# Kernel optimization log

Measured on AMD Instinct MI355X. Metric: run time of the kernel, lower is better.

The kernel has to match this reference:

```python
"""Hybrid decoder trunk: two layers of parallel head-group token mixing (Hymba style) plus a squared-ReLU MLP.

Each layer:
  h   = RMSNorm(x)
  P   = h @ w_in      single combined input projection; its columns are partitioned into
        [conv B | conv C | conv h | ret q | ret k | ret v | ret gate | mla c_q | mla c_kv | mla k_rope]
  A   = B * dwconv3(C * h_conv)                       short gated causal convolution, 256 channels
  Rt  = swish(g) * GroupRMS(chunkwise retention)      4 heads, per-head decay gamma_h
  M   = multi-head latent attention (low-rank q / kv, decoupled rotary key, QK-norm), 8 heads
  x   = x + concat(A, Rt, M) @ w_out                  single output projection
  x   = x + relu(RMSNorm(x) @ w_mlp_in)^2 @ w_mlp_out
16 learned meta tokens are prepended before layer 1 (positions 0..15) and dropped at the end.

Inputs:  x (BATCH, SEQ, D_MODEL) float32 and per-layer parameters stacked on a leading DEPTH axis.
Output:  (BATCH, SEQ, D_MODEL).
"""
import math
import jax, jax.numpy as jnp
from jax import lax

D_MODEL = 1024
BATCH = 32
SEQ = 2048
DEPTH = 2

N_META = 16
CHUNK = 128
Q_BLOCK = 128
CONV_W = 256
CONV_K = 3
RET_HEADS = 4
RET_DK = 64
RET_DV = 64
MLA_HEADS = 8
MLA_NOPE = 64
MLA_ROPE = 32
MLA_V = 64
MLA_QK = MLA_NOPE + MLA_ROPE
Q_LORA = 256
KV_LORA = 128
MIX_OUT = CONV_W + RET_HEADS * RET_DV + MLA_HEADS * MLA_V
D_FF = 4 * D_MODEL
ROPE_BASE = 10000.0
NORM_EPS = 1e-6
IN_SIZES = (CONV_W, CONV_W, CONV_W,
            RET_HEADS * RET_DK, RET_HEADS * RET_DK, RET_HEADS * RET_DV, RET_HEADS * RET_DV,
            Q_LORA, KV_LORA, MLA_ROPE)
D_IN = sum(IN_SIZES)


def rms_norm(x, g):
    xf = x.astype(jnp.float32)
    y = xf * lax.rsqrt(jnp.mean(jnp.square(xf), axis=-1, keepdims=True) + NORM_EPS)
    return (y * g.astype(jnp.float32)).astype(x.dtype)


def rope_tables(n_pos, dim, dtype):
    inv = 1.0 / (ROPE_BASE ** (jnp.arange(0, dim, 2, dtype=jnp.float32) / dim))
    ang = jnp.arange(n_pos, dtype=jnp.float32)[:, None] * inv[None, :]
    return jnp.cos(ang).astype(dtype), jnp.sin(ang).astype(dtype)


def apply_rope(x, cos, sin):
    x1, x2 = jnp.split(x, 2, axis=-1)
    c = cos[None, :, None, :]
    s = sin[None, :, None, :]
    return jnp.concatenate([x1 * c - x2 * s, x2 * c + x1 * s], axis=-1)


def causal_dwconv(u, w):
    return lax.conv_general_dilated(
        u, w[:, None, :].astype(u.dtype), window_strides=(1,), padding=[(CONV_K - 1, 0)],
        dimension_numbers=('NWC', 'WIO', 'NWC'), feature_group_count=u.shape[-1])


def chunkwise_retention(q, k, v):
    B, T, H, dk = q.shape
    dv = v.shape[-1]
    pad = CHUNK - N_META
    f32 = jnp.float32
    padw = ((0, 0), (pad, 0), (0, 0), (0, 0))
    qp = jnp.pad(q.astype(f32), padw)
    kp = jnp.pad(k.astype(f32), padw)
    vp = jnp.pad(v.astype(f32), padw)
    n = (T + pad) // CHUNK

    def to_chunks(a):
        return a.reshape(B, n, CHUNK, H, a.shape[-1]).transpose(1, 0, 3, 2, 4)

    log_g = jnp.log1p(-jnp.exp2(-5.0 - jnp.arange(H, dtype=f32)))
    idx = jnp.arange(CHUNK, dtype=f32)
    diff = idx[:, None] - idx[None, :]
    decay = jnp.where(diff >= 0, jnp.exp(jnp.maximum(diff, 0.0)[None] * log_g[:, None, None]), 0.0)
    xi = jnp.exp((idx[None, :] + 1.0) * log_g[:, None])[..., None]
    zeta = jnp.exp((CHUNK - 1.0 - idx[None, :]) * log_g[:, None])[..., None]
    chunk_decay = jnp.exp(CHUNK * log_g)[:, None, None]

    def step(state, xs):
        qc, kc, vc = xs
        scores = jnp.einsum('bhid,bhjd->bhij', qc, kc) * decay
        inner = jnp.einsum('bhij,bhje->bhie', scores, vc)
        cross = jnp.einsum('bhid,bhde->bhie', qc, state) * xi
        new_state = chunk_decay * state + jnp.einsum('bhjd,bhje->bhde', kc * zeta, vc)
        return new_state, inner + cross

    state0 = jnp.zeros((B, H, dk, dv), f32)
    _, out = lax.scan(step, state0, (to_chunks(qp), to_chunks(kp), to_chunks(vp)))
    out = out.transpose(1, 0, 3, 2, 4).reshape(B, n * CHUNK, H, dv)[:, pad:]
    return out.astype(q.dtype)


def block_causal_attention(q, k, v):
    T = q.shape[1]
    scale = 1.0 / math.sqrt(q.shape[-1])
    bounds = [(0, N_META)] + [(s, min(s + Q_BLOCK, T)) for s in range(N_META, T, Q_BLOCK)]
    outs = []
    for s, e in bounds:
        qb, kb, vb = q[:, s:e], k[:, :e], v[:, :e]
        logits = jnp.einsum('bqhd,bkhd->bhqk', qb, kb).astype(jnp.float32) * scale
        mask = jnp.arange(e)[None, :] <= jnp.arange(s, e)[:, None]
        p = jax.nn.softmax(jnp.where(mask, logits, -jnp.inf), axis=-1).astype(vb.dtype)
        outs.append(jnp.einsum('bhqk,bkhd->bqhd', p, vb))
    return jnp.concatenate(outs, axis=1)


def hybrid_layer(x, cos_r, sin_r, cos_m, sin_m, attn_norm_g, w_in, conv_w, ret_gn_g,
                 q_norm_g, w_uq, kv_norm_g, w_ukv, q_head_norm_g, k_head_norm_g, w_out,
                 mlp_norm_g, w_mlp_in, w_mlp_out):
    B, T, _ = x.shape
    h = rms_norm(x, attn_norm_g)
    proj = h @ w_in
    offs = []
    acc = 0
    for sz in IN_SIZES[:-1]:
        acc += sz
        offs.append(acc)
    cb, cc, ch, rq, rk, rv, rg, cq, ckv, kr = jnp.split(proj, offs, axis=-1)

    y_conv = cb * causal_dwconv(cc * ch, conv_w)

    q_r = apply_rope(rq.reshape(B, T, RET_HEADS, RET_DK), cos_r, sin_r)
    k_r = apply_rope(rk.reshape(B, T, RET_HEADS, RET_DK), cos_r, sin_r) * (RET_DK ** -0.5)
    v_r = rv.reshape(B, T, RET_HEADS, RET_DV)
    o_r = rms_norm(chunkwise_retention(q_r, k_r, v_r), ret_gn_g)
    y_ret = jax.nn.silu(rg) * o_r.reshape(B, T, RET_HEADS * RET_DV)

    q_m = (rms_norm(cq, q_norm_g) @ w_uq).reshape(B, T, MLA_HEADS, MLA_QK)
    kv = (rms_norm(ckv, kv_norm_g) @ w_ukv).reshape(B, T, MLA_HEADS, MLA_NOPE + MLA_V)
    k_nope, v_m = kv[..., :MLA_NOPE], kv[..., MLA_NOPE:]
    k_rope = jnp.broadcast_to(kr[:, :, None, :], (B, T, MLA_HEADS, MLA_ROPE))
    k_m = jnp.concatenate([k_nope, k_rope], axis=-1)
    q_m = rms_norm(q_m, q_head_norm_g)
    k_m = rms_norm(k_m, k_head_norm_g)
    q_m = jnp.concatenate([q_m[..., :MLA_NOPE], apply_rope(q_m[..., MLA_NOPE:], cos_m, sin_m)], axis=-1)
    k_m = jnp.concatenate([k_m[..., :MLA_NOPE], apply_rope(k_m[..., MLA_NOPE:], cos_m, sin_m)], axis=-1)
    y_mla = block_causal_attention(q_m, k_m, v_m).reshape(B, T, MLA_HEADS * MLA_V)

    x = x + jnp.concatenate([y_conv, y_ret, y_mla], axis=-1) @ w_out

    u = rms_norm(x, mlp_norm_g) @ w_mlp_in
    return x + jnp.square(jax.nn.relu(u)) @ w_mlp_out


def setup_inputs(seed: int = 0) -> dict:
    key = jax.random.key(seed)
    ks = jax.random.split(key, 16)
    nrm = jax.random.normal

    def gain(k, shape):
        return 1.0 + 0.02 * nrm(k, shape, jnp.float32)

    return {
        "x": nrm(ks[0], (BATCH, SEQ, D_MODEL), jnp.float32),
        "meta_tokens": nrm(ks[1], (N_META, D_MODEL), jnp.float32),
        "attn_norm_g": gain(ks[2], (DEPTH, D_MODEL)),
        "w_in": nrm(ks[3], (DEPTH, D_MODEL, D_IN), jnp.float32) * D_MODEL ** -0.5,
        "conv_w": nrm(ks[4], (DEPTH, CONV_K, CONV_W), jnp.float32) * CONV_K ** -0.5,
        "ret_gn_g": gain(ks[5], (DEPTH, RET_HEADS, RET_DV)),
        "q_norm_g": gain(ks[6], (DEPTH, Q_LORA)),
        "w_uq": nrm(ks[7], (DEPTH, Q_LORA, MLA_HEADS * MLA_QK), jnp.float32) * Q_LORA ** -0.5,
        "kv_norm_g": gain(ks[8], (DEPTH, KV_LORA)),
        "w_ukv": nrm(ks[9], (DEPTH, KV_LORA, MLA_HEADS * (MLA_NOPE + MLA_V)), jnp.float32) * KV_LORA ** -0.5,
        "q_head_norm_g": gain(ks[10], (DEPTH, MLA_QK)),
        "k_head_norm_g": gain(ks[11], (DEPTH, MLA_QK)),
        "w_out": nrm(ks[12], (DEPTH, MIX_OUT, D_MODEL), jnp.float32) * MIX_OUT ** -0.5,
        "mlp_norm_g": gain(ks[13], (DEPTH, D_MODEL)),
        "w_mlp_in": nrm(ks[14], (DEPTH, D_MODEL, D_FF), jnp.float32) * D_MODEL ** -0.5,
        "w_mlp_out": nrm(ks[15], (DEPTH, D_FF, D_MODEL), jnp.float32) * D_FF ** -0.5,
    }


def reference(x, meta_tokens, attn_norm_g, w_in, conv_w, ret_gn_g, q_norm_g, w_uq, kv_norm_g,
              w_ukv, q_head_norm_g, k_head_norm_g, w_out, mlp_norm_g, w_mlp_in, w_mlp_out):
    B = x.shape[0]
    meta = jnp.broadcast_to(meta_tokens.astype(x.dtype)[None], (B, N_META, D_MODEL))
    h = jnp.concatenate([meta, x], axis=1)
    T = h.shape[1]
    cos_r, sin_r = rope_tables(T, RET_DK, h.dtype)
    cos_m, sin_m = rope_tables(T, MLA_ROPE, h.dtype)
    for l in range(DEPTH):
        h = hybrid_layer(h, cos_r, sin_r, cos_m, sin_m, attn_norm_g[l], w_in[l], conv_w[l],
                         ret_gn_g[l], q_norm_g[l], w_uq[l], kv_norm_g[l], w_ukv[l],
                         q_head_norm_g[l], k_head_norm_g[l], w_out[l], mlp_norm_g[l],
                         w_mlp_in[l], w_mlp_out[l])
    return h[:, N_META:]
```

## Files before the change

### kernel.hip

```cpp
#include <hip/hip_runtime.h>
#include <hip/hip_cooperative_groups.h>
#include <cstdio>
#include <cstdint>
#include <cmath>
namespace cg = cooperative_groups;
#ifndef MK_MULTI
#define MK_MULTI 0
#endif
namespace pg8 {
#define PG8_LAS __attribute__((address_space(3)))
typedef unsigned short bf16_t;
typedef short bf16x8 __attribute__((ext_vector_type(8)));
typedef float f32x4 __attribute__((ext_vector_type(4)));
typedef unsigned u32x4 __attribute__((ext_vector_type(4)));
typedef unsigned u32x2 __attribute__((ext_vector_type(2)));
constexpr int BM = 256, BK = 64, HALF = 128, HTB = HALF * BK * 2  , STAGE_BYTES = 8 * HTB, NXCD = 8, WGM = 8;

__host__ __device__ __forceinline__ int lds_byte(int r, int c) { const int st = (r >> 4) * 2 + (c >> 5), rr = r & 15, cc = c & 31, ob = rr * 64 + cc * 2; return st * 1024 + (ob ^ (((ob >> 9) & 1) << 5)); }
__host__ __device__ __forceinline__ void stage_rc(int b, int& R, int& C) { const int st = b / 1024, sb = b % 1024, swz = sb ^ (((sb >> 9) & 1) << 5); R = (st >> 1) * 16 + swz / 64; C = (st & 1) * 32 + (swz % 64) / 2; }
__host__ __device__ __forceinline__ int perm32(int rho) { const int n = rho >> 4, i = rho & 15; return 8 * (i >> 2) + 4 * n + (i & 3); }

__device__ __forceinline__ int lane_asm() { int l; asm volatile("v_mbcnt_lo_u32_b32 %0, -1, 0\n\tv_mbcnt_hi_u32_b32 %0, -1, %0" : "=v"(l)); return l; }
__device__ __forceinline__ int opaque_tid() { int t = threadIdx.x; asm volatile("" : "+v"(t)); return t; }
struct Unit { int pm, pn; };
// ... 230 lines not shown
__device__ __forceinline__ unsigned f2bf(float f) { unsigned u = __builtin_bit_cast(unsigned, f); return (u + 0x7fffu + ((u >> 16) & 1u)) >> 16; }
__device__ __forceinline__ unsigned pk2(float lo, float hi) { return f2bf(lo) | (f2bf(hi) << 16); }
__device__ __forceinline__ float bflo(unsigned w) { return __uint_as_float(w << 16); }
__device__ __forceinline__ float bfhi(unsigned w) { return __uint_as_float(w & 0xffff0000u); }
__device__ __forceinline__ float bf1(bf16 h) { return __uint_as_float((unsigned)h << 16); }
__device__ __forceinline__ float dpp_add(float v, int ctrl_b1, int ctrl_4e, int ctrl_hm, int ctrl_m) { return v; }
__device__ __forceinline__ float wave_sum(float v) {
    v += __int_as_float(__builtin_amdgcn_update_dpp(0, __float_as_int(v), 0xB1, 0xF, 0xF, false));
    v += __int_as_float(__builtin_amdgcn_update_dpp(0, __float_as_int(v), 0x4E, 0xF, 0xF, false));
    v += __int_as_float(__builtin_amdgcn_update_dpp(0, __float_as_int(v), 0x141, 0xF, 0xF, false));
    v += __int_as_float(__builtin_amdgcn_update_dpp(0, __float_as_int(v), 0x140, 0xF, 0xF, false));
    return pg8::fq_sum(v);
}

namespace att {
typedef float f32x2_t __attribute__((ext_vector_type(2))); typedef __bf16 bf16x2_t __attribute__((ext_vector_type(2)));
__device__ __forceinline__ unsigned cvtpk(float lo, float hi) { f32x2_t v = {lo, hi}; bf16x2_t b = __builtin_convertvector(v, bf16x2_t); return __builtin_bit_cast(unsigned, b); }
constexpr int VP = 144;
__device__ __forceinline__ float xhalf_max(float v) { auto rr = __builtin_amdgcn_permlane32_swap(__float_as_uint(v), __float_as_uint(v), false, false); return fmaxf(__uint_as_float(rr[0]), __uint_as_float(rr[1])); }
__device__ __forceinline__ float xhalf_sum(float v) { auto rr = __builtin_amdgcn_permlane32_swap(__float_as_uint(v), __float_as_uint(v), false, false); return __uint_as_float(rr[0]) + __uint_as_float(rr[1]); }
template <int DQK, bool SM>
__device__ __forceinline__ void unit(LAS unsigned char* lds, const bf16* Q, int ldq, const bf16* K, int ldk, const bf16* V, int ldv, bf16* O, int ldo,
                                     const bf16* G, int ldg, const float* gain, float lg2, int b, int q0, int qend, const int tid_in, const float* sqa, const float* qgain, const f32x2* mtab) {
    constexpr int KP = DQK * 2 + 16, CH = DQK / 8, ND = DQK / 16, KB = 64 * KP, VB = 64 * VP, SB = KB + VB;
    int tid_o = tid_in + pg8::lane_asm();
    const int tid = tid_o, lane = tid & 63, wid = __builtin_amdgcn_readfirstlane(tid >> 6), r32 = lane & 31, hi = lane >> 5;
    const int q0w = q0 + 32 * wid, tq = q0w + r32;
    const bool wact = q0w < qend;
    bf16x8 qr[ND];
    const int qrow = rowof(b, tq < TT ? tq : TT - 1);
    { const bf16* qp = Q + (size_t)qrow * ldq + 8 * hi;
#pragma unroll
      for (int d0 = 0; d0 < ND; ++d0) qr[d0] = *(const bf16x8*)(qp + 16 * d0); }
    if (SM) {
        const int tpos = tq < TT ? tq : TT - 1;
        float ss = 0.f;
#pragma unroll
        for (int d0 = 0; d0 < ND; ++d0) { const u32x4 w = __builtin_bit_cast(u32x4, qr[d0]);
#pragma unroll
            for (int e = 0; e < 4; ++e) { const float a0 = bflo(w[e]), a1 = bfhi(w[e]); ss += a0 * a0 + a1 * a1; } }
        ss = xhalf_sum(ss);
        const float rs = QSCALE / sqrtf(ss * (1.f / 96.f) + EPS);
#pragma unroll
        for (int d0 = 0; d0 < 4; ++d0) { const u32x4 w = __builtin_bit_cast(u32x4, qr[d0]); const f32x4 g0 = *(const f32x4*)(qgain + 16 * d0 + 8 * hi), g1 = *(const f32x4*)(qgain + 16 * d0 + 8 * hi + 4); u32x4 o;
            o[0] = cvtpk(bflo(w[0]) * rs * g0[0], bfhi(w[0]) * rs * g0[1]); o[1] = cvtpk(bflo(w[1]) * rs * g0[2], bfhi(w[1]) * rs * g0[3]);
            o[2] = cvtpk(bflo(w[2]) * rs * g1[0], bfhi(w[2]) * rs * g1[1]); o[3] = cvtpk(bflo(w[3]) * rs * g1[2], bfhi(w[3]) * rs * g1[3]);
            qr[d0] = __builtin_bit_cast(bf16x8, o); }
        { const u32x4 w1 = __builtin_bit_cast(u32x4, qr[4]), w2 = __builtin_bit_cast(u32x4, qr[5]); const f32x4* cs = (const f32x4*)(mtab + tpos * 16 + 8 * hi);
          const float* ga = qgain + 64 + 8 * hi; const float* gb = qgain + 80 + 8 * hi; u32x4 o1, o2;
#pragma unroll
          for (int e = 0; e < 4; ++e) { const f32x4 c4 = cs[e];
              const float a0 = bflo(w1[e]) * rs * ga[2 * e], a1 = bfhi(w1[e]) * rs * ga[2 * e + 1], b0 = bflo(w2[e]) * rs * gb[2 * e], b1 = bfhi(w2[e]) * rs * gb[2 * e + 1];
              o1[e] = cvtpk(a0 * c4.x - b0 * c4.y, a1 * c4.z - b1 * c4.w); o2[e] = cvtpk(b0 * c4.x + a0 * c4.y, b1 * c4.z + a1 * c4.w); }
          qr[4] = __builtin_bit_cast(bf16x8, o1); qr[5] = __builtin_bit_cast(bf16x8, o2); }
    }
    const int ntiles = (qend - 1) / 64 + 1;
    const int nw = wact ? ((q0w + 31) / 64 + 1 < ntiles ? (q0w + 31) / 64 + 1 : ntiles) : 0;
    const int nfull = (q0w + 1) / 64;
    const int kkey0 = tid / CH, kch0 = tid % CH; constexpr bool has2 = 64 * CH > 512;
    const int kc1 = 512 + (tid >> 1), kkey1 = kc1 / CH, kch1 = kc1 % CH, khalf = tid & 1;
    const int vkey = tid & 63, vch = tid >> 6;
    const int pr32 = (r32 & 0x13) | ((r32 & 4) << 1) | ((r32 & 8) >> 1);
    const int koff = pr32 * KP + 16 * hi, voff = KB + r32 * VP + 16 * hi;
    u32x4 kreg0A, kreg0B, vregA, vregB; u32x2 kreg1A, kreg1B;
#define ATT_LOADK(j, S) do { int r0_ = 64 * (j) + kkey0; r0_ = r0_ < TT ? r0_ : TT - 1; kreg0##S = *(const u32x4*)(K + (size_t)rowof(b, r0_) * ldk + 8 * kch0); \
        if (has2) { int r1_ = 64 * (j) + kkey1; r1_ = r1_ < TT ? r1_ : TT - 1; kreg1##S = *(const u32x2*)(K + (size_t)rowof(b, r1_) * ldk + 8 * kch1 + 4 * khalf); } } while (0)
#define ATT_LOADV(j, S) do { int rv_ = 64 * (j) + vkey; rv_ = rv_ < TT ? rv_ : TT - 1; vreg##S = *(const u32x4*)(V + (size_t)rowof(b, rv_) * ldv + 8 * vch); } while (0)
#define ATT_STOREK(so, S) do { *(LAS u32x4*)(lds + (so) + kkey0 * KP + 16 * kch0) = kreg0##S; if (has2) *(LAS u32x2*)(lds + (so) + kkey1 * KP + 16 * kch1 + 8 * khalf) = kreg1##S; } while (0)
#define ATT_STOREV(so, S) do { LAS unsigned char* vd_ = lds + (so) + KB + (8 * vch) * VP + 2 * vkey; \
        _Pragma("unroll") for (int i_ = 0; i_ < 8; ++i_) { const unsigned w_ = vreg##S[i_ >> 1]; *(LAS unsigned short*)(vd_ + i_ * VP) = (unsigned short)((i_ & 1) ? (w_ >> 16) : (w_ & 0xffffu)); } } while (0)
#define ATT_KREAD(so) do { const LAS unsigned char* kb_ = lds + (so) + koff; \
        _Pragma("unroll") for (int d0 = 0; d0 < ND; ++d0) { kf0[d0] = *(const LAS bf16x8*)(kb_ + 32 * d0); kf1[d0] = *(const LAS bf16x8*)(kb_ + 32 * KP + 32 * d0); } } while (0)
#define ATT_VREAD(so) do { const LAS unsigned char* vb_ = lds + (so) + voff; \
        _Pragma("unroll") for (int ks = 0; ks < 4; ++ks) { vf0[ks] = *(const LAS bf16x8*)(vb_ + 32 * ks); vf1[ks] = *(const LAS bf16x8*)(vb_ + 32 * VP + 32 * ks); } } while (0)
#define ATT_QKM(S0, S1) do { \
        _Pragma("unroll") for (int r_ = 0; r_ < 16; ++r_) { S0[r_] = 0.f; S1[r_] = 0.f; } \
        _Pragma("unroll") for (int d0 = 0; d0 < ND; ++d0) { \
            S0 = __builtin_amdgcn_mfma_f32_32x32x16_bf16(kf0[d0], qr[d0], S0, 0, 0, 0); S1 = __builtin_amdgcn_mfma_f32_32x32x16_bf16(kf1[d0], qr[d0], S1, 0, 0, 0); } } while (0)
#define ATT_QKI(S0, S1, so) do { const LAS unsigned char* kb_ = lds + (so) + koff; \
        _Pragma("unroll") for (int r_ = 0; r_ < 16; ++r_) { S0[r_] = 0.f; S1[r_] = 0.f; } \
        _Pragma("unroll") for (int d0 = 0; d0 < ND; ++d0) { const bf16x8 k0_ = *(const LAS bf16x8*)(kb_ + 32 * d0), k1_ = *(const LAS bf16x8*)(kb_ + 32 * KP + 32 * d0); \
            S0 = __builtin_amdgcn_mfma_f32_32x32x16_bf16(k0_, qr[d0], S0, 0, 0, 0); S1 = __builtin_amdgcn_mfma_f32_32x32x16_bf16(k1_, qr[d0], S1, 0, 0, 0); } } while (0)
#define ATT_TILE(j, so, MASK, VPRE) do { const int kbase_ = 64 * (j) + 8 * hi; \
        if (SM) { \
            if (MASK) { _Pragma("unroll") for (int r = 0; r < 16; ++r) { const int kk = kbase_ + 16 * (r >> 3) + (r & 7); if (kk > tq) s0[r] = -INFINITY; if (kk + 32 > tq) s1[r] = -INFINITY; } } \
            float mx = fmaxf(s0[0], s1[0]); \
            _Pragma("unroll") for (int r = 1; r < 16; ++r) mx = fmaxf(mx, fmaxf(s0[r], s1[r])); \
            mx = xhalf_max(mx); \
            const float mn = fmaxf(m_run, mx), alpha = __builtin_amdgcn_exp2f(m_run - mn); m_run = mn; \
            float ps = 0.f; \
            _Pragma("unroll") for (int r = 0; r < 16; ++r) { s0[r] = __builtin_amdgcn_exp2f(s0[r] - mn); s1[r] = __builtin_amdgcn_exp2f(s1[r] - mn); ps += s0[r] + s1[r]; } \
            l_run = l_run * alpha + ps; \
            _Pragma("unroll") for (int r = 0; r < 16; ++r) { o0[r] *= alpha; o1[r] *= alpha; } \
        } else { \
            const float rf0 = __builtin_amdgcn_exp2f(lg2 * (float)(tq - kbase_)), rf1 = rf0 * c32; \
            _Pragma("unroll") for (int r = 0; r < 16; ++r) { s0[r] = (s0[r] * cfac[r]) * rf0; s1[r] = (s1[r] * cfac[r]) * rf1; } \
            if (MASK) { _Pragma("unroll") for (int r = 0; r < 16; ++r) { const int kk = kbase_ + 16 * (r >> 3) + (r & 7); if (kk > tq) s0[r] = 0.f; if (kk + 32 > tq) s1[r] = 0.f; } } \
        } \
        u32x4 pw[4]; \
        _Pragma("unroll") for (int ks = 0; ks < 2; ++ks) { \
            pw[ks] = (u32x4){cvtpk(s0[8 * ks], s0[8 * ks + 1]), cvtpk(s0[8 * ks + 2], s0[8 * ks + 3]), cvtpk(s0[8 * ks + 4], s0[8 * ks + 5]), cvtpk(s0[8 * ks + 6], s0[8 * ks + 7])}; \
            pw[2 + ks] = (u32x4){cvtpk(s1[8 * ks], s1[8 * ks + 1]), cvtpk(s1[8 * ks + 2], s1[8 * ks + 3]), cvtpk(s1[8 * ks + 4], s1[8 * ks + 5]), cvtpk(s1[8 * ks + 6], s1[8 * ks + 7])}; } \
        const LAS unsigned char* vb_ = lds + (so) + voff; \
        _Pragma("unroll") for (int ks = 0; ks < 4; ++ks) { const bf16x8 pf_ = __builtin_bit_cast(bf16x8, pw[ks]); \
            const bf16x8 v0_ = (VPRE) ? vf0[ks] : *(const LAS bf16x8*)(vb_ + 32 * ks), v1_ = (VPRE) ? vf1[ks] : *(const LAS bf16x8*)(vb_ + 32 * VP + 32 * ks); \
            o0 = __builtin_amdgcn_mfma_f32_32x32x16_bf16(v0_, pf_, o0, 0, 0, 0); o1 = __builtin_amdgcn_mfma_f32_32x32x16_bf16(v1_, pf_, o1, 0, 0, 0); } } while (0)
    f32x16 o0, o1, s0, s1, t0, t1; bf16x8 kf0[ND], kf1[ND], vf0[4], vf1[4];
#pragma unroll
    for (int r = 0; r < 16; ++r) { o0[r] = 0.f; o1[r] = 0.f; s0[r] = 0.f; s1[r] = 0.f; t0[r] = 0.f; t1[r] = 0.f; }
    float m_run = -INFINITY, l_run = 0.f;
    float cfac[16]; const float c32 = SM ? 0.f : __builtin_amdgcn_exp2f(-32.f * lg2);
#pragma unroll
    for (int r = 0; r < 16; ++r) cfac[r] = SM ? 0.f : __builtin_amdgcn_exp2f(-lg2 * (float)(16 * (r >> 3) + (r & 7)));
    int so_c = 0, so_n = SB, so_nn = 2 * SB;
    ATT_LOADK(0, A); ATT_LOADV(0, A); ATT_STOREK(0, A); ATT_STOREV(0, A);
    if (ntiles > 1) { ATT_LOADK(1, A); ATT_LOADV(1, A); ATT_STOREK(SB, A); ATT_STOREV(SB, A); }
    if (ntiles > 2) { ATT_LOADK(2, B); ATT_LOADV(2, B); }
    __syncthreads();
    if (nw > 0) ATT_QKI(s0, s1, 0);
#define ATT_ITER(J, SL, SS) do { const int j = (J); \
        if (j + 3 < ntiles) { ATT_LOADK(j + 3, SL); ATT_LOADV(j + 3, SL); } \
        if (j + 1 < nw && j < nfull) { \
            if (SM) { \
                ATT_QKI(t0, t1, so_n); \
                ATT_TILE(j, so_c, false, false); \
            } else if (wid < 4) { \
                ATT_QKI(t0, t1, so_n); __builtin_amdgcn_sched_barrier(0); \
                ATT_TILE(j, so_c, false, false); \
            } else { \
                ATT_TILE(j, so_c, false, false); __builtin_amdgcn_sched_barrier(0); \
                ATT_QKI(t0, t1, so_n); \
            } \
_Pragma("unroll") \
            for (int r = 0; r < 16; ++r) { s0[r] = t0[r]; s1[r] = t1[r]; } \
        } else if (j < nw) { \
            if (SM) { if (j + 1 < nw) ATT_QKI(t0, t1, so_n); ATT_TILE(j, so_c, true, false); } \
            else { if (j + 1 < nw) ATT_QKI(t0, t1, so_n); ATT_TILE(j, so_c, true, false); } \
_Pragma("unroll") \
            for (int r = 0; r < 16; ++r) { s0[r] = t0[r]; s1[r] = t1[r]; } \
        } \
        if (j + 2 < ntiles) { ATT_STOREK(so_nn, SS); ATT_STOREV(so_nn, SS); } \
        __syncthreads(); \
        { const int t_ = so_c; so_c = so_n; so_n = so_nn; so_nn = t_; } } while (0)
    for (int jj = 0; jj < ntiles; jj += 2) { ATT_ITER(jj, A, B); if (jj + 1 < ntiles) ATT_ITER(jj + 1, B, A); }
#undef ATT_ITER
#undef ATT_LOADK
#undef ATT_LOADV
#undef ATT_STOREK
#undef ATT_STOREV
#undef ATT_KREAD
#undef ATT_VREAD
#undef ATT_QKM
#undef ATT_QKI
#undef ATT_TILE
    if (wact) {
        if (SM) {
            const float l = xhalf_sum(l_run), inv = 1.f / l;
            if (tq < qend) { bf16* op = O + (size_t)qrow * ldo + 4 * hi;
#pragma unroll
                for (int g = 0; g < 4; ++g) {
                    u32x2 a, bq; a.x = cvtpk(o0[4 * g] * inv, o0[4 * g + 1] * inv); a.y = cvtpk(o0[4 * g + 2] * inv, o0[4 * g + 3] * inv);
                    bq.x = cvtpk(o1[4 * g] * inv, o1[4 * g + 1] * inv); bq.y = cvtpk(o1[4 * g + 2] * inv, o1[4 * g + 3] * inv);
                    *(u32x2*)(op + 8 * g) = a; *(u32x2*)(op + 32 + 8 * g) = bq; } }
        } else {
            float ss = 0.f;
#pragma unroll
            for (int r = 0; r < 16; ++r) ss += o0[r] * o0[r] + o1[r] * o1[r];
            ss = xhalf_sum(ss);
            const float rs = 1.0f / sqrtf(ss * (1.f / 64.f) + EPS);
            if (tq < qend) { bf16* op = O + (size_t)qrow * ldo + 4 * hi; const bf16* gp = G + (size_t)qrow * ldg + 4 * hi; const float* gn = gain + 4 * hi;
#pragma unroll
                for (int g = 0; g < 4; ++g) {
#pragma unroll
                    for (int db = 0; db < 2; ++db) {
                        const u32x2 gw = *(const u32x2*)(gp + 32 * db + 8 * g); const f32x4 ga = *(const f32x4*)(gn + 32 * db + 8 * g);
                        float gv[4] = {bflo(gw.x), bfhi(gw.x), bflo(gw.y), bfhi(gw.y)}; float y[4];
#pragma unroll
                        for (int e = 0; e < 4; ++e) { const float ov = db ? o1[4 * g + e] : o0[4 * g + e]; const float sg = gv[e] / (1.f + __expf(-gv[e])); y[e] = ov * rs * ga[e] * sg; }
                        u32x2 w; w.x = cvtpk(y[0], y[1]); w.y = cvtpk(y[2], y[3]); *(u32x2*)(op + 32 * db + 8 * g) = w; } } }
        }
    }
}
}

struct Args { const float* in[16]; float* out; unsigned char* ws; int ph_lo, ph_hi; };
typedef const __attribute__((address_space(4))) Args* KArgsP;
#define RT   ((f32x2*)(ws + WS_RT))
#define MT   ((f32x2*)(ws + WS_MT))
#define WIN  ((bf16*)(ws + WS_WIN))
#define WUQ  ((bf16*)(ws + WS_WUQ))
#define WUKV ((bf16*)(ws + WS_WUKV))
#define WOUT ((bf16*)(ws + WS_WOUT))
#define W1   ((bf16*)(ws + WS_W1))
#define W2   ((bf16*)(ws + WS_W2))
#define XR   ((bf16*)(ws + WS_X))
#define XN   ((bf16*)(ws + WS_XN))
#define MIX  ((bf16*)(ws + WS_XN))
#define PROJ ((bf16*)(ws + WS_PROJ))
#define QRAW ((bf16*)(ws + WS_QRAW))
#define KVR  ((bf16*)(ws + WS_KV))
#define HB   ((bf16*)(ws + WS_H))
#define SSX  ((float*)(ws + WS_SSX))
#define SSQ  ((float*)(ws + WS_SSQ))
#define SSKV ((float*)(ws + WS_SSKV))
#define SQA  ((float*)(ws + WS_SQA))
enum { I_X = 0, I_META, I_ANG, I_WIN, I_CONVW, I_RETG, I_QNG, I_WUQ, I_KVNG, I_WUKV, I_QHG, I_KHG, I_WOUT, I_MLPG, I_W1, I_W2 };
constexpr int NPP = 7, NPHASE = 1 + NPP * DEPTH;

__device__ __forceinline__ void p0_transpose_item(const float* W, const float* gk, int K, int N, bf16* WT, LAS float* scr, int item, int lane) {
    const int nblk = N / 32, kb = item / nblk, nb = item % nblk, k0 = 64 * kb, n0 = 32 * nb;
#pragma unroll 8
    for (int i = 0; i < 32; ++i) { const int kk = 2 * i + (lane >> 5); const float gv = gk ? gk[k0 + kk] : 1.f; scr[kk * 33 + (lane & 31)] = W[(size_t)(k0 + kk) * N + n0 + (lane & 31)] * gv; }
    asm volatile("s_waitcnt lgkmcnt(0)" ::: "memory");
    const int c = lane & 7;
#pragma unroll
    for (int j = 0; j < 4; ++j) { const int n = (lane >> 3) + 8 * j; const LAS float* s = scr + (8 * c) * 33 + n;
        u32x4 o; o.x = pk2(s[0 * 33], s[1 * 33]); o.y = pk2(s[2 * 33], s[3 * 33]); o.z = pk2(s[4 * 33], s[5 * 33]); o.w = pk2(s[6 * 33], s[7 * 33]);
        *(u32x4*)(WT + (size_t)(n0 + n) * K + k0 + 8 * c) = o; }
    asm volatile("s_waitcnt lgkmcnt(0)" ::: "memory");
}
__device__ __forceinline__ void row_prep(const float* xrow, bf16* orow, float* ss16, int lane) {
    const f32x4* xr = (const f32x4*)xrow + lane;
    f32x4 v[4]; float s = 0.f;
#pragma unroll
    for (int j = 0; j < 4; ++j) { v[j] = xr[64 * j]; s += (v[j].x * v[j].x + v[j].y * v[j].y) + (v[j].z * v[j].z + v[j].w * v[j].w); }
    const float tot = wave_sum(s);
    if (lane < 16) ss16[lane] = lane == 0 ? tot : 0.f;
    unsigned long long* o8 = (unsigned long long*)orow + lane;
#pragma unroll
    for (int j = 0; j < 4; ++j) o8[64 * j] = (unsigned long long)att::cvtpk(v[j].x, v[j].y) | ((unsigned long long)att::cvtpk(v[j].z, v[j].w) << 32);
}
__device__ __forceinline__ f32x2 cossin(float ang) {
    const float n = rintf(ang * 0.15915494309189535f);
    float r = fmaf(-n, 6.28125f, ang); r = fmaf(-n, 0.0019353071795864769f, r);
    const float rev = r * 0.15915494309189535f;
    f32x2 o; o.x = __builtin_amdgcn_cosf(rev); o.y = __builtin_amdgcn_sinf(rev); return o;
}

#define XB_TMO      128
#define XB_XCNT(j)  (256  + 64 * (j))
#define XB_XSUB(j)  (1280 + 64 * (j))
#define XB_XGEN(j)  (2304 + 64 * (j))
#define XB_TOP      3328
#define XB_TOPGEN   3392
#define XCD_BAR_WORDS 3456
// ... 36 lines not shown
        unsigned* bar = b.bar;
        __builtin_amdgcn_s_waitcnt(0);
        unsigned nloc = b.st[0], nx = b.st[1];
        if (nloc == 0u) { xcd_barrier_complete(bar, b.x, nloc, nx); b.st[0] = nloc; b.st[1] = nx; }
        const unsigned old = xb_add(&bar[XB_XSUB(b.x)], 1u);
        const unsigned gen = old / nloc;
        if (old + 1u == (gen + 1u) * nloc) {
            __builtin_amdgcn_fence(__ATOMIC_RELEASE, "agent");
            asm volatile("s_waitcnt vmcnt(0)" ::: "memory");
            const unsigned og = xb_add(&bar[XB_TOP], 1u);
            const unsigned tg = og / nx;
            if (og + 1u == (tg + 1u) * nx) xb_add(&bar[XB_TOPGEN], 1u);
            else XB_SPIN(xb_ld(&bar[XB_TOPGEN]) == tg, bar);
            __builtin_amdgcn_fence(__ATOMIC_ACQUIRE, "agent");
            xb_add(&bar[XB_XGEN(b.x)], 1u);
            asm volatile("s_waitcnt vmcnt(0)" ::: "memory");
        } else {
            XB_SPIN(xb_ld(&bar[XB_XGEN(b.x)]) == gen, bar);
            __builtin_amdgcn_fence(__ATOMIC_ACQUIRE, "agent");
            asm volatile("s_waitcnt vmcnt(0)" ::: "memory");
        }
    }
    __syncthreads();
}

struct EpiMeta { int mode, need_rs; float rs_div; bf16* O; int ldc; bf16* xr; };
__device__ __forceinline__ void meta_gemm(const bf16* A, int lda, const bf16* Bt, int N, int K, const EpiMeta& E, int gw, int NGW, int lane) {
    for (int n = gw; n < N; n += NGW) {
        float acc[16], ssa[16];
#pragma unroll
        for (int r = 0; r < 16; ++r) { acc[r] = 0.f; ssa[r] = 0.f; }
        for (int c = lane; c < K / 8; c += 64) {
            const u32x4 w = *(const u32x4*)(Bt + (size_t)n * K + 8 * c);
            float wf[8];
#pragma unroll
            for (int e = 0; e < 4; ++e) { wf[2 * e] = bflo(w[e]); wf[2 * e + 1] = bfhi(w[e]); }
#pragma unroll
            for (int r = 0; r < 16; ++r) { const u32x4 a = *(const u32x4*)(A + (size_t)r * lda + 8 * c);
#pragma unroll
                for (int e = 0; e < 4; ++e) { const float a0 = bflo(a[e]), a1 = bfhi(a[e]); acc[r] += a0 * wf[2 * e] + a1 * wf[2 * e + 1]; ssa[r] += a0 * a0 + a1 * a1; } }
        }
        float mine = 0.f, myss = 0.f;
#pragma unroll
        for (int r = 0; r < 16; ++r) { const float s = wave_sum(acc[r]), q = E.need_rs ? wave_sum(ssa[r]) : 0.f; if (lane == r) { mine = s; myss = q; } }
        if (lane < 16) { const int r = lane;
            if (E.mode < 2) { float v = mine * (E.need_rs ? 1.0f / sqrtf(myss * E.rs_div + EPS) : 1.f); if (E.mode == 1) { v = fmaxf(v, 0.f); v = v * v; } E.O[(size_t)(MR0 + r) * E.ldc + n] = (bf16)f2bf(v); }
            else { bf16* p = E.xr + (size_t)(MR0 + r) * DM + n; *p = (bf16)f2bf(bf1(*p) + mine); } }
    }
}

__global__ void __launch_bounds__(NWAVES * 64, 2) hybrid_fwd(Args args) {
#define LANE pg8::lane_asm()
#define TID (wave * 64 + pg8::lane_asm())
    extern __shared__ __attribute__((aligned(16))) unsigned char lds_raw[];
    LAS unsigned char* lds = (LAS unsigned char*)lds_raw;
    cg::grid_group grid = cg::this_grid();
    const int G = gridDim.x, NGW = G * NWAVES;
    const int wave_s = __builtin_amdgcn_readfirstlane((int)threadIdx.x >> 6);
    if (threadIdx.x < 2) ((LAS unsigned*)(lds + XB_LDS_OFF))[threadIdx.x] = 0u;
    __syncthreads();
    if (args.ph_hi - args.ph_lo > 1) (void)xcd_barrier_post((unsigned*)args.ws, (volatile LAS unsigned*)(lds + XB_LDS_OFF));
    const int lo = args.ph_lo, hi = args.ph_hi;
    for (int ph = lo; ph < hi; ++ph) {
        KArgsP ap = (KArgsP)__builtin_amdgcn_kernarg_segment_ptr(); asm volatile("" : "+s"(ap));
        unsigned char* const ws = ap->ws;
        int wave = wave_s; asm volatile("" : "+s"(wave));
        const int gw = blockIdx.x * NWAVES + wave;
        const int l = ph == 0 ? 0 : (ph - 1) / NPP, k = ph == 0 ? -1 : (ph - 1) % NPP;
        if (k == -1) {
            LAS float* scr = (LAS float*)(lds + wave * 16384);
            constexpr int I_IN = 16 * 69, I_UQ = 4 * 24, I_UKV = 2 * 32, I_O = 16 * 32, I_1 = 16 * 128, I_2 = 64 * 32, I_L = I_IN + I_UQ + I_UKV + I_O + I_1 + I_2;
            for (int it = gw; it < DEPTH * I_L; it += NGW) {
                const int ll = it / I_L; int r = it - ll * I_L;
                if (r < I_IN) { p0_transpose_item(ap->in[I_WIN] + (size_t)ll * DM * DIN, ap->in[I_ANG] + ll * DM, DM, DIN, WIN + (size_t)ll * DINP * DM, scr, r, LANE); continue; } r -= I_IN;
// ... 69 lines not shown
                  for (int c = 0; c < 8; ++c) w[c] = *(const u32x4*)(kn + 8 * c);
#pragma unroll
                  for (int c = 0; c < 4; ++c) r[c] = *(const u32x4*)(pr + C_KR + 8 * c);
#pragma unroll
                  for (int c = 0; c < 8; ++c)
#pragma unroll
                      for (int e = 0; e < 4; ++e) { const float a0 = bflo(w[c][e]), a1 = bfhi(w[c][e]); ssn += a0 * a0 + a1 * a1; }
#pragma unroll
                  for (int c = 0; c < 4; ++c)
#pragma unroll
                      for (int e = 0; e < 4; ++e) { const float a0 = bflo(r[c][e]), a1 = bfhi(r[c][e]); ssr += a0 * a0 + a1 * a1; }
                  const float rs = 1.0f / sqrtf((ssn + ssr) * (1.f / 96.f) + EPS), rn = rs;
#pragma unroll
                  for (int c = 0; c < 8; ++c) { u32x4 o;
#pragma unroll
                      for (int e = 0; e < 4; ++e) o[e] = att::cvtpk(bflo(w[c][e]) * rn * kg[8 * c + 2 * e], bfhi(w[c][e]) * rn * kg[8 * c + 2 * e + 1]);
                      *(u32x4*)(ko + 8 * c) = o; }
#pragma unroll
                  for (int cc = 0; cc < 2; ++cc) { u32x4 o1, o2;
#pragma unroll
                      for (int e = 0; e < 4; ++e) { const int i = 8 * cc + 2 * e; const f32x4 c4 = mt[4 * cc + e];
                          const float a0 = bflo(r[cc][e]) * rs * kg[64 + i], a1 = bfhi(r[cc][e]) * rs * kg[64 + i + 1], b0 = bflo(r[2 + cc][e]) * rs * kg[80 + i], b1 = bfhi(r[2 + cc][e]) * rs * kg[80 + i + 1];
                          o1[e] = att::cvtpk(a0 * c4.x - b0 * c4.y, a1 * c4.z - b1 * c4.w); o2[e] = att::cvtpk(b0 * c4.x + a0 * c4.y, b1 * c4.z + a1 * c4.w); }
                      *(u32x4*)(ko + 64 + 8 * cc) = o1; *(u32x4*)(ko + 80 + 8 * cc) = o2; }
                }
            }
        } else {
            for (int item = blockIdx.x; item < 524; item += G) {
                if (item < 256 || (item >= 512 && item < 520)) { const bool meta = item >= 512; const int b = meta ? 0 : item >> 3, h = item & 7;
                    const bf16* Qp = QRAW + 96 * h; const bf16* Kp = PROJ + 96 * h; const bf16* Vp = KVR + 128 * h + 64; bf16* Op = MIX + 512 + 64 * h;
                    if (meta) att::unit<96, true>(lds, Qp, 768, Kp, DINP, Vp, 1024, Op, DM, nullptr, 0, nullptr, 0.f, b, 0, 16, wave * 64, SQA, ap->in[I_QHG] + l * 96, MT);
                    else for (int blk = 8; blk >= 1; --blk) { const int q0 = 16 + 256 * (blk - 1);
                        att::unit<96, true>(lds, Qp, 768, Kp, DINP, Vp, 1024, Op, DM, nullptr, 0, nullptr, 0.f, b, q0, q0 + 256, wave * 64, SQA, ap->in[I_QHG] + l * 96, MT); }
                } else { const bool meta = item >= 520; const int it = item - 256, bh = it >> 1, hf = it & 1, b = meta ? 0 : bh >> 2, h = meta ? item - 520 : bh & 3;
                    const bf16* Pp = PROJ + 64 * h; bf16* Op = MIX + 256 + 64 * h; const float* gn = ap->in[I_RETG] + l * 256 + 64 * h;
                    const float lg2 = log2f(1.0f - exp2f(-5.0f - (float)h)); const unsigned bm = hf ? 0x0CCu : 0x132u;
                    if (meta) att::unit<64, false>(lds, Pp + C_RQ, DINP, Pp + C_RK, DINP, Pp + C_RV, DINP, Op, DM, Pp + C_RG, DINP, gn, lg2, b, 0, 16, wave * 64, nullptr, nullptr, nullptr);
                    else for (int blk = 8; blk >= 1; --blk) { if (!((bm >> blk) & 1u)) continue; const int q0 = 16 + 256 * (blk - 1);
                        att::unit<64, false>(lds, Pp + C_RQ, DINP, Pp + C_RK, DINP, Pp + C_RV, DINP, Op, DM, Pp + C_RG, DINP, gn, lg2, b, q0, q0 + 256, wave * 64, nullptr, nullptr, nullptr); }
                }
            }
        }
        if (ph + 1 < hi) {
            if (lo < 0) grid.sync();
            { XcdBarrier xbar; xbar.bar = (unsigned*)ws; xbar.x = xb_xcc_id(); xbar.st = (volatile LAS unsigned*)(lds + XB_LDS_OFF); xcd_barrier(xbar); }
        }
    }
}
#undef LANE
#undef TID

extern "C" void kernel_launch(void* const* d_in, const int* in_sizes, int n_in, void* d_out, int out_size, void* d_ws, size_t ws_size, hipStream_t stream) {
    static int grid = 0;
    if (grid == 0) {
        if (n_in != 16 || out_size != MREAL * DM || ws_size < WS_END) { fprintf(stderr, "kernel_launch: unexpected shapes (n_in %d, out %d, ws %zu)\n", n_in, out_size, ws_size); grid = -1; return; }
        int dev = 0, cus = 0, per_cu = 0;
        if (hipGetDevice(&dev) != hipSuccess || hipDeviceGetAttribute(&cus, hipDeviceAttributeMultiprocessorCount, dev) != hipSuccess) { grid = -1; return; }
        if (hipFuncSetAttribute((const void*)hybrid_fwd, hipFuncAttributeMaxDynamicSharedMemorySize, LDS_BYTES) != hipSuccess) { fprintf(stderr, "kernel_launch: hipFuncSetAttribute failed\n"); grid = -1; return; }
        if (hipOccupancyMaxActiveBlocksPerMultiprocessor(&per_cu, (const void*)hybrid_fwd, NWAVES * 64, LDS_BYTES) != hipSuccess || per_cu < 1) { fprintf(stderr, "kernel_launch: occupancy query says %d\n", per_cu); per_cu = 1; }
        (void)hipGetLastError();
        grid = cus;
    }
    if (grid < 0) return;
    if (hipMemsetAsync(d_ws, 0, 16384, stream) != hipSuccess) { fprintf(stderr, "kernel_launch: hipMemsetAsync of the barrier words failed\n"); return; }
    Args a{};
    for (int i = 0; i < 16; ++i) a.in[i] = (const float*)d_in[i];
    a.out = (float*)d_out; a.ws = (unsigned char*)d_ws;
// ... 10 lines not shown
```

Measured before the change: 4.762 ms.

## Overlap Q-norm with K/V prefetch, widen output stores, use dot2 in skinny GEMV

In the attention unit, the first two K/V tiles are loaded before the Q RMSNorm/rotary math and stored to LDS only afterwards, so the global load latency is hidden behind that compute. Output stores are repacked with a cross-half permlane swap so each lane writes 16-byte chunks instead of 8-byte ones. The weight transpose loads float4 vectors, and the small-M GEMV path uses v_dot2c_f32_bf16 inline asm with batched A loads. The retention work-item mapping is also reordered. These are several independent micro-optimizations; they add register pressure, and the inline asm dot path relies on a trailing s_nop for hazards.

```diff
diff --git a/kernel.hip b/kernel.hip
--- a/kernel.hip
+++ b/kernel.hip
@@ -286,28 +286,6 @@
     { const bf16* qp = Q + (size_t)qrow * ldq + 8 * hi;
 #pragma unroll
       for (int d0 = 0; d0 < ND; ++d0) qr[d0] = *(const bf16x8*)(qp + 16 * d0); }
-    if (SM) {
-        const int tpos = tq < TT ? tq : TT - 1;
-        float ss = 0.f;
-#pragma unroll
-        for (int d0 = 0; d0 < ND; ++d0) { const u32x4 w = __builtin_bit_cast(u32x4, qr[d0]);
-#pragma unroll
-            for (int e = 0; e < 4; ++e) { const float a0 = bflo(w[e]), a1 = bfhi(w[e]); ss += a0 * a0 + a1 * a1; } }
-        ss = xhalf_sum(ss);
-        const float rs = QSCALE / sqrtf(ss * (1.f / 96.f) + EPS);
-#pragma unroll
-        for (int d0 = 0; d0 < 4; ++d0) { const u32x4 w = __builtin_bit_cast(u32x4, qr[d0]); const f32x4 g0 = *(const f32x4*)(qgain + 16 * d0 + 8 * hi), g1 = *(const f32x4*)(qgain + 16 * d0 + 8 * hi + 4); u32x4 o;
-            o[0] = cvtpk(bflo(w[0]) * rs * g0[0], bfhi(w[0]) * rs * g0[1]); o[1] = cvtpk(bflo(w[1]) * rs * g0[2], bfhi(w[1]) * rs * g0[3]);
-            o[2] = cvtpk(bflo(w[2]) * rs * g1[0], bfhi(w[2]) * rs * g1[1]); o[3] = cvtpk(bflo(w[3]) * rs * g1[2], bfhi(w[3]) * rs * g1[3]);
-            qr[d0] = __builtin_bit_cast(bf16x8, o); }
-        { const u32x4 w1 = __builtin_bit_cast(u32x4, qr[4]), w2 = __builtin_bit_cast(u32x4, qr[5]); const f32x4* cs = (const f32x4*)(mtab + tpos * 16 + 8 * hi);
-          const float* ga = qgain + 64 + 8 * hi; const float* gb = qgain + 80 + 8 * hi; u32x4 o1, o2;
-#pragma unroll
-          for (int e = 0; e < 4; ++e) { const f32x4 c4 = cs[e];
-              const float a0 = bflo(w1[e]) * rs * ga[2 * e], a1 = bfhi(w1[e]) * rs * ga[2 * e + 1], b0 = bflo(w2[e]) * rs * gb[2 * e], b1 = bfhi(w2[e]) * rs * gb[2 * e + 1];
-              o1[e] = cvtpk(a0 * c4.x - b0 * c4.y, a1 * c4.z - b1 * c4.w); o2[e] = cvtpk(b0 * c4.x + a0 * c4.y, b1 * c4.z + a1 * c4.w); }
-          qr[4] = __builtin_bit_cast(bf16x8, o1); qr[5] = __builtin_bit_cast(bf16x8, o2); }
-    }
     const int ntiles = (qend - 1) / 64 + 1;
     const int nw = wact ? ((q0w + 31) / 64 + 1 < ntiles ? (q0w + 31) / 64 + 1 : ntiles) : 0;
     const int nfull = (q0w + 1) / 64;
@@ -367,8 +345,32 @@
 #pragma unroll
     for (int r = 0; r < 16; ++r) cfac[r] = SM ? 0.f : __builtin_amdgcn_exp2f(-lg2 * (float)(16 * (r >> 3) + (r & 7)));
     int so_c = 0, so_n = SB, so_nn = 2 * SB;
-    ATT_LOADK(0, A); ATT_LOADV(0, A); ATT_STOREK(0, A); ATT_STOREV(0, A);
-    if (ntiles > 1) { ATT_LOADK(1, A); ATT_LOADV(1, A); ATT_STOREK(SB, A); ATT_STOREV(SB, A); }
+    ATT_LOADK(0, A); ATT_LOADV(0, A);
+    if (ntiles > 1) { ATT_LOADK(1, B); ATT_LOADV(1, B); }
+    if (SM) {
+        const int tpos = tq < TT ? tq : TT - 1;
+        float ss = 0.f;
+#pragma unroll
+        for (int d0 = 0; d0 < ND; ++d0) { const u32x4 w = __builtin_bit_cast(u32x4, qr[d0]);
+#pragma unroll
+            for (int e = 0; e < 4; ++e) { const float a0 = bflo(w[e]), a1 = bfhi(w[e]); ss += a0 * a0 + a1 * a1; } }
+        ss = xhalf_sum(ss);
+        const float rs = QSCALE / sqrtf(ss * (1.f / 96.f) + EPS);
+#pragma unroll
+        for (int d0 = 0; d0 < 4; ++d0) { const u32x4 w = __builtin_bit_cast(u32x4, qr[d0]); const f32x4 g0 = *(const f32x4*)(qgain + 16 * d0 + 8 * hi), g1 = *(const f32x4*)(qgain + 16 * d0 + 8 * hi + 4); u32x4 o;
+            o[0] = cvtpk(bflo(w[0]) * rs * g0[0], bfhi(w[0]) * rs * g0[1]); o[1] = cvtpk(bflo(w[1]) * rs * g0[2], bfhi(w[1]) * rs * g0[3]);
+            o[2] = cvtpk(bflo(w[2]) * rs * g1[0], bfhi(w[2]) * rs * g1[1]); o[3] = cvtpk(bflo(w[3]) * rs * g1[2], bfhi(w[3]) * rs * g1[3]);
+            qr[d0] = __builtin_bit_cast(bf16x8, o); }
+        { const u32x4 w1 = __builtin_bit_cast(u32x4, qr[4]), w2 = __builtin_bit_cast(u32x4, qr[5]); const f32x4* cs = (const f32x4*)(mtab + tpos * 16 + 8 * hi);
+          const float* ga = qgain + 64 + 8 * hi; const float* gb = qgain + 80 + 8 * hi; u32x4 o1, o2;
+#pragma unroll
+          for (int e = 0; e < 4; ++e) { const f32x4 c4 = cs[e];
+              const float a0 = bflo(w1[e]) * rs * ga[2 * e], a1 = bfhi(w1[e]) * rs * ga[2 * e + 1], b0 = bflo(w2[e]) * rs * gb[2 * e], b1 = bfhi(w2[e]) * rs * gb[2 * e + 1];
+              o1[e] = cvtpk(a0 * c4.x - b0 * c4.y, a1 * c4.z - b1 * c4.w); o2[e] = cvtpk(b0 * c4.x + a0 * c4.y, b1 * c4.z + a1 * c4.w); }
+          qr[4] = __builtin_bit_cast(bf16x8, o1); qr[5] = __builtin_bit_cast(bf16x8, o2); }
+    }
+    ATT_STOREK(0, A); ATT_STOREV(0, A);
+    if (ntiles > 1) { ATT_STOREK(SB, B); ATT_STOREV(SB, B); }
     if (ntiles > 2) { ATT_LOADK(2, B); ATT_LOADV(2, B); }
     __syncthreads();
     if (nw > 0) ATT_QKI(s0, s1, 0);
@@ -410,28 +412,39 @@
     if (wact) {
         if (SM) {
             const float l = xhalf_sum(l_run), inv = 1.f / l;
-            if (tq < qend) { bf16* op = O + (size_t)qrow * ldo + 4 * hi;
-#pragma unroll
-                for (int g = 0; g < 4; ++g) {
-                    u32x2 a, bq; a.x = cvtpk(o0[4 * g] * inv, o0[4 * g + 1] * inv); a.y = cvtpk(o0[4 * g + 2] * inv, o0[4 * g + 3] * inv);
-                    bq.x = cvtpk(o1[4 * g] * inv, o1[4 * g + 1] * inv); bq.y = cvtpk(o1[4 * g + 2] * inv, o1[4 * g + 3] * inv);
-                    *(u32x2*)(op + 8 * g) = a; *(u32x2*)(op + 32 + 8 * g) = bq; } }
+            u32x2 pa[2][4];
+#pragma unroll
+            for (int g = 0; g < 4; ++g) { pa[0][g].x = cvtpk(o0[4 * g] * inv, o0[4 * g + 1] * inv); pa[0][g].y = cvtpk(o0[4 * g + 2] * inv, o0[4 * g + 3] * inv);
+                                          pa[1][g].x = cvtpk(o1[4 * g] * inv, o1[4 * g + 1] * inv); pa[1][g].y = cvtpk(o1[4 * g + 2] * inv, o1[4 * g + 3] * inv); }
+            bf16* op = O + (size_t)qrow * ldo + 8 * hi;
+#pragma unroll
+            for (int db = 0; db < 2; ++db)
+#pragma unroll
+                for (int p = 0; p < 2; ++p) { auto rx = __builtin_amdgcn_permlane32_swap(pa[db][2 * p].x, pa[db][2 * p + 1].x, false, false); auto ry = __builtin_amdgcn_permlane32_swap(pa[db][2 * p].y, pa[db][2 * p + 1].y, false, false);
+                    const u32x4 w = {rx[0], ry[0], rx[1], ry[1]}; if (tq < qend) *(u32x4*)(op + 32 * db + 16 * p) = w; }
         } else {
             float ss = 0.f;
 #pragma unroll
             for (int r = 0; r < 16; ++r) ss += o0[r] * o0[r] + o1[r] * o1[r];
             ss = xhalf_sum(ss);
             const float rs = 1.0f / sqrtf(ss * (1.f / 64.f) + EPS);
-            if (tq < qend) { bf16* op = O + (size_t)qrow * ldo + 4 * hi; const bf16* gp = G + (size_t)qrow * ldg + 4 * hi; const float* gn = gain + 4 * hi;
-#pragma unroll
-                for (int g = 0; g < 4; ++g) {
-#pragma unroll
-                    for (int db = 0; db < 2; ++db) {
-                        const u32x2 gw = *(const u32x2*)(gp + 32 * db + 8 * g); const f32x4 ga = *(const f32x4*)(gn + 32 * db + 8 * g);
-                        float gv[4] = {bflo(gw.x), bfhi(gw.x), bflo(gw.y), bfhi(gw.y)}; float y[4];
-#pragma unroll
-                        for (int e = 0; e < 4; ++e) { const float ov = db ? o1[4 * g + e] : o0[4 * g + e]; const float sg = gv[e] / (1.f + __expf(-gv[e])); y[e] = ov * rs * ga[e] * sg; }
-                        u32x2 w; w.x = cvtpk(y[0], y[1]); w.y = cvtpk(y[2], y[3]); *(u32x2*)(op + 32 * db + 8 * g) = w; } } }
+            u32x2 pa[2][4];
+            { const bf16* gp = G + (size_t)qrow * ldg + 4 * hi; const float* gn = gain + 4 * hi;
+#pragma unroll
+              for (int g = 0; g < 4; ++g) {
+#pragma unroll
+                  for (int db = 0; db < 2; ++db) {
+                      const u32x2 gw = *(const u32x2*)(gp + 32 * db + 8 * g); const f32x4 ga = *(const f32x4*)(gn + 32 * db + 8 * g);
+                      float gv[4] = {bflo(gw.x), bfhi(gw.x), bflo(gw.y), bfhi(gw.y)}; float y[4];
+#pragma unroll
+                      for (int e = 0; e < 4; ++e) { const float ov = db ? o1[4 * g + e] : o0[4 * g + e]; const float sg = gv[e] / (1.f + __expf(-gv[e])); y[e] = ov * rs * ga[e] * sg; }
+                      pa[db][g].x = cvtpk(y[0], y[1]); pa[db][g].y = cvtpk(y[2], y[3]); } } }
+            bf16* op = O + (size_t)qrow * ldo + 8 * hi;
+#pragma unroll
+            for (int db = 0; db < 2; ++db)
+#pragma unroll
+                for (int p = 0; p < 2; ++p) { auto rx = __builtin_amdgcn_permlane32_swap(pa[db][2 * p].x, pa[db][2 * p + 1].x, false, false); auto ry = __builtin_amdgcn_permlane32_swap(pa[db][2 * p].y, pa[db][2 * p + 1].y, false, false);
+                    const u32x4 w = {rx[0], ry[0], rx[1], ry[1]}; if (tq < qend) *(u32x4*)(op + 32 * db + 16 * p) = w; }
         }
     }
 }
@@ -463,8 +476,9 @@
 
 __device__ __forceinline__ void p0_transpose_item(const float* W, const float* gk, int K, int N, bf16* WT, LAS float* scr, int item, int lane) {
     const int nblk = N / 32, kb = item / nblk, nb = item % nblk, k0 = 64 * kb, n0 = 32 * nb;
-#pragma unroll 8
-    for (int i = 0; i < 32; ++i) { const int kk = 2 * i + (lane >> 5); const float gv = gk ? gk[k0 + kk] : 1.f; scr[kk * 33 + (lane & 31)] = W[(size_t)(k0 + kk) * N + n0 + (lane & 31)] * gv; }
+#pragma unroll
+    for (int i = 0; i < 8; ++i) { const int kk = 8 * i + (lane >> 3), q = lane & 7; const float gv = gk ? gk[k0 + kk] : 1.f;
+        const f32x4 v = *(const f32x4*)(W + (size_t)(k0 + kk) * N + n0 + 4 * q); LAS float* d = scr + kk * 33 + 4 * q; d[0] = v.x * gv; d[1] = v.y * gv; d[2] = v.z * gv; d[3] = v.w * gv; }
     asm volatile("s_waitcnt lgkmcnt(0)" ::: "memory");
     const int c = lane & 7;
 #pragma unroll
@@ -567,14 +581,19 @@
         for (int r = 0; r < 16; ++r) { acc[r] = 0.f; ssa[r] = 0.f; }
         for (int c = lane; c < K / 8; c += 64) {
             const u32x4 w = *(const u32x4*)(Bt + (size_t)n * K + 8 * c);
-            float wf[8];
-#pragma unroll
-            for (int e = 0; e < 4; ++e) { wf[2 * e] = bflo(w[e]); wf[2 * e + 1] = bfhi(w[e]); }
-#pragma unroll
-            for (int r = 0; r < 16; ++r) { const u32x4 a = *(const u32x4*)(A + (size_t)r * lda + 8 * c);
-#pragma unroll
-                for (int e = 0; e < 4; ++e) { const float a0 = bflo(a[e]), a1 = bfhi(a[e]); acc[r] += a0 * wf[2 * e] + a1 * wf[2 * e + 1]; ssa[r] += a0 * a0 + a1 * a1; } }
+            u32x4 a[16];
+#pragma unroll
+            for (int r = 0; r < 16; ++r) a[r] = *(const u32x4*)(A + (size_t)r * lda + 8 * c);
+#pragma unroll
+            for (int r = 0; r < 16; ++r) {
+#pragma unroll
+                for (int e = 0; e < 4; ++e) asm volatile("v_dot2c_f32_bf16 %0, %1, %2" : "+v"(acc[r]) : "v"(a[r][e]), "v"(w[e]));
+                if (E.need_rs) {
+#pragma unroll
+                    for (int e = 0; e < 4; ++e) asm volatile("v_dot2c_f32_bf16 %0, %1, %2" : "+v"(ssa[r]) : "v"(a[r][e]), "v"(a[r][e])); }
+            }
         }
+        asm volatile("s_nop 3" ::: "memory");
         float mine = 0.f, myss = 0.f;
 #pragma unroll
         for (int r = 0; r < 16; ++r) { const float s = wave_sum(acc[r]), q = E.need_rs ? wave_sum(ssa[r]) : 0.f; if (lane == r) { mine = s; myss = q; } }
@@ -710,7 +729,7 @@
                     if (meta) att::unit<96, true>(lds, Qp, 768, Kp, DINP, Vp, 1024, Op, DM, nullptr, 0, nullptr, 0.f, b, 0, 16, wave * 64, SQA, ap->in[I_QHG] + l * 96, MT);
                     else for (int blk = 8; blk >= 1; --blk) { const int q0 = 16 + 256 * (blk - 1);
                         att::unit<96, true>(lds, Qp, 768, Kp, DINP, Vp, 1024, Op, DM, nullptr, 0, nullptr, 0.f, b, q0, q0 + 256, wave * 64, SQA, ap->in[I_QHG] + l * 96, MT); }
-                } else { const bool meta = item >= 520; const int it = item - 256, bh = it >> 1, hf = it & 1, b = meta ? 0 : bh >> 2, h = meta ? item - 520 : bh & 3;
+                } else { const bool meta = item >= 520; const int it = item - 256, bh = ((it >> 4) << 3) | (it & 7), hf = (it >> 3) & 1  , b = meta ? 0 : bh >> 2, h = meta ? item - 520 : bh & 3;
                     const bf16* Pp = PROJ + 64 * h; bf16* Op = MIX + 256 + 64 * h; const float* gn = ap->in[I_RETG] + l * 256 + 64 * h;
                     const float lg2 = log2f(1.0f - exp2f(-5.0f - (float)h)); const unsigned bm = hf ? 0x0CCu : 0x132u;
                     if (meta) att::unit<64, false>(lds, Pp + C_RQ, DINP, Pp + C_RK, DINP, Pp + C_RV, DINP, Op, DM, Pp + C_RG, DINP, gn, lg2, b, 0, 16, wave * 64, nullptr, nullptr, nullptr);
```

New measurement: 4.686 ms. About the same (-1.6%).
